# Optimization experiments

Hardware: AMD Instinct MI355X
Metric: run time of the kernel (lower is better)

## Reference

```python
import jax, jax.numpy as jnp
from jax import lax

D_MODEL = 1024
BATCH = 8
SEQ = 4096
DEPTH = 2
DEC_BATCH = 16
DEC_SEQ = 32
PAST_LEN = 1024

EXPAND = 2
MIX_WIDTH = EXPAND * D_MODEL
N_A_LAYERS = DEPTH // 2
N_B_LAYERS = DEPTH - N_A_LAYERS
RWKV_HEAD = 64
RWKV_HEADS = MIX_WIDTH // RWKV_HEAD
DECAY_RANK = 64
ICLR_RANK = 64
SB_HEAD = 128
SB_HEADS = MIX_WIDTH // SB_HEAD
BLOCK_Q = 128
RMS_EPS = 1e-6
GN_EPS = 64e-5
L2_EPS = 1e-12


def rms_norm(x, g):
    xf = x.astype(jnp.float32)
    y = xf * lax.rsqrt(jnp.mean(xf * xf, axis=-1, keepdims=True) + RMS_EPS)
    return y.astype(x.dtype) * g


def ada_modulate(x, c, g, w_ada, b_ada):
    shift, scale, gate = jnp.split(c @ w_ada + b_ada, 3, axis=-1)
    h = rms_norm(x, g) * (1 + scale[:, None]) + shift[:, None]
    return h, gate[:, None]


def l2_normalize(x):
    xf = x.astype(jnp.float32)
    return (xf * lax.rsqrt(jnp.sum(xf * xf, axis=-1, keepdims=True) + L2_EPS)).astype(x.dtype)


def rwkv7_recurrence(r, decay, k, v, kk, a, s0):
    def step(s, inp):
        r_t, w_t, k_t, v_t, kk_t, a_t = inp
        s_kk = jnp.einsum('bhvk,bhk->bhv', s, kk_t)
        s = (s * w_t[:, :, None, :]
             - s_kk[..., None] * (kk_t * a_t)[:, :, None, :]
             + v_t[..., None] * k_t[:, :, None, :])
        return s, jnp.einsum('bhvk,bhk->bhv', s, r_t)
    xs = tuple(jnp.swapaxes(t.astype(jnp.float32), 0, 1) for t in (r, decay, k, v, kk, a))
    s_fin, ys = lax.scan(step, s0.astype(jnp.float32), xs)
    return jnp.swapaxes(ys, 0, 1).astype(v.dtype), s_fin.astype(s0.dtype)


def rwkv7_layer(x, c, shift_prev, s0, norm_g, ada_w, ada_b, w_in, mu_in, mu_w, mu_a,
                w0, w1, w2, a0, a1, a2, k_k, k_a, r_k, ln_g, ln_b, w_out):
    B, T, _ = x.shape
    h, gate = ada_modulate(x, c, norm_g, ada_w, ada_b)
    h_prev = jnp.concatenate([shift_prev[:, None].astype(h.dtype), h[:, :-1]], axis=1)
    dx = h_prev - h
    w_mu = (w_in.reshape(D_MODEL, 4, MIX_WIDTH) * mu_in.T[:, :, None]).reshape(D_MODEL, 4 * MIX_WIDTH)
    proj = jnp.concatenate([h, dx], axis=-1) @ jnp.concatenate([w_in, w_mu], axis=0)
    r, k, v, z = jnp.split(proj, 4, axis=-1)
    xw = h + dx * mu_w
    xa = h + dx * mu_a
    w_log = -jax.nn.softplus(-(w0 + jnp.tanh(xw @ w1) @ w2)) - 0.5
    decay = jnp.exp(-jnp.exp(w_log.astype(jnp.float32)))
    a = jax.nn.sigmoid(a0 + (xa @ a1) @ a2)
    heads = lambda t: t.reshape(B, T, RWKV_HEADS, RWKV_HEAD)
    r, k, v, a, decay = heads(r), heads(k), heads(v), heads(a), heads(decay)
    kk = l2_normalize(k * k_k.reshape(RWKV_HEADS, RWKV_HEAD))
    k = k * (1 + (a - 1) * k_a.reshape(RWKV_HEADS, RWKV_HEAD))
    y, s_new = rwkv7_recurrence(r, decay, k, v, kk, a, s0)
    yf = y.astype(jnp.float32)
    mean = jnp.mean(yf, axis=-1, keepdims=True)
    var = jnp.mean(jnp.square(yf - mean), axis=-1, keepdims=True)
    y = ((yf - mean) * lax.rsqrt(var + GN_EPS)).astype(y.dtype)
    y = y * ln_g.reshape(RWKV_HEADS, RWKV_HEAD) + ln_b.reshape(RWKV_HEADS, RWKV_HEAD)
    y = y + jnp.sum(r * k * r_k, axis=-1, keepdims=True) * v
    y = y.reshape(B, T, MIX_WIDTH) * jax.nn.silu(z)
    return x + gate * (y @ w_out), h[:, -1], s_new


def head_rms(x, g):
    xf = x.astype(jnp.float32)
    y = xf * lax.rsqrt(jnp.mean(xf * xf, axis=-1, keepdims=True) + RMS_EPS)
    return y.astype(x.dtype) * g


def shared_kv(x_mid, kv_norm_g, kv_w, k_gain):
    B, T, _ = x_mid.shape
    k, v = jnp.split(rms_norm(x_mid, kv_norm_g) @ kv_w, 2, axis=-1)
    k = head_rms(k.reshape(B, T, SB_HEADS, SB_HEAD), k_gain)
    return k, v.reshape(B, T, SB_HEADS, SB_HEAD)


def sb_block(q, k, v, q_start):
    Tq, Tk = q.shape[1], k.shape[1]
    z = jnp.einsum('bqhd,bkhd->bhqk', q, k).astype(jnp.float32) * (SB_HEAD ** -0.5)
    q_pos = q_start + jnp.arange(Tq)
    k_pos = jnp.arange(Tk)
    mask = k_pos[None, :] < q_pos[:, None]
    log_stay = jnp.where(mask, jax.nn.log_sigmoid(-z), 0.0)
    tail = lax.cumsum(log_stay, axis=3, reverse=True) - log_stay
    weights = jnp.where(mask, jnp.exp(jax.nn.log_sigmoid(z) + tail), 0.0)
    return jnp.einsum('bhqk,bkhd->bqhd', weights.astype(v.dtype), v)


def sb_sweep(q, k, v, offset):
    T = q.shape[1]
    outs = []
    for s in range(0, T, BLOCK_Q):
        e = min(s + BLOCK_Q, T)
        outs.append(sb_block(q[:, s:e], k[:, :offset + e], v[:, :offset + e], offset + s))
    return jnp.concatenate(outs, axis=1)


def sb_layer(x, c, k_all, v_all, offset, norm_g, ada_w, ada_b, w_in, q_gain, w_out):
    B, T, _ = x.shape
    h, gate = ada_modulate(x, c, norm_g, ada_w, ada_b)
    q, z = jnp.split(h @ w_in, 2, axis=-1)
    q = head_rms(q.reshape(B, T, SB_HEADS, SB_HEAD), q_gain)
    o = sb_sweep(q, k_all, v_all, offset).reshape(B, T, MIX_WIDTH)
    return x + gate * ((o * jax.nn.silu(z)) @ w_out)


def trunk(x, c, past_k, past_v, shift0, wkv0, p):
    new_shift, new_wkv = [], []
    k_new = v_new = k_all = v_all = None
    offset = 0 if past_k is None else past_k.shape[1]
    for layer in range(DEPTH):
        if layer < N_A_LAYERS:
            i = layer
            x, sh, s = rwkv7_layer(
                x, c, shift0[i], wkv0[i], p['a_norm_g'][i], p['a_ada_w'][i], p['a_ada_b'][i],
                p['a_w_in'][i], p['a_mu_in'][i], p['a_mu_w'][i], p['a_mu_a'][i],
                p['a_w0'][i], p['a_w1'][i], p['a_w2'][i], p['a_a0'][i], p['a_a1'][i], p['a_a2'][i],
                p['a_k_k'][i], p['a_k_a'][i], p['a_r_k'][i], p['a_ln_g'][i], p['a_ln_b'][i],
                p['a_w_out'][i])
            new_shift.append(sh)
            new_wkv.append(s)
            if layer == N_A_LAYERS - 1:
                k_new, v_new = shared_kv(x, p['kv_norm_g'], p['kv_w'], p['k_gain'])
                if past_k is None:
                    k_all, v_all = k_new, v_new
                else:
                    k_all = jnp.concatenate([past_k.astype(k_new.dtype), k_new], axis=1)
                    v_all = jnp.concatenate([past_v.astype(v_new.dtype), v_new], axis=1)
        else:
            j = layer - N_A_LAYERS
            x = sb_layer(x, c, k_all, v_all, offset, p['b_norm_g'][j], p['b_ada_w'][j],
                         p['b_ada_b'][j], p['b_w_in'][j], p['b_q_gain'][j], p['b_w_out'][j])
    return x, k_new, v_new, jnp.stack(new_wkv), jnp.stack(new_shift)


def setup_inputs(seed: int = 0) -> dict:
    key = jax.random.key(seed)
    ks = iter(jax.random.split(key, 48))
    f32 = jnp.float32
    nrm = lambda shape, s: jax.random.normal(next(ks), shape, f32) * s
    uni = lambda shape: jax.random.uniform(next(ks), shape, f32)
    D, E, NA, NB = D_MODEL, MIX_WIDTH, N_A_LAYERS, N_B_LAYERS
    return {
        'x_prompt': nrm((BATCH, SEQ, D), 1.0),
        'x_sample': nrm((DEC_BATCH, DEC_SEQ, D), 1.0),
        'cache_k': nrm((DEC_BATCH, PAST_LEN, SB_HEADS, SB_HEAD), 1.0),
        'cache_v': nrm((DEC_BATCH, PAST_LEN, SB_HEADS, SB_HEAD), 1.0),
        'state_wkv': nrm((NA, DEC_BATCH, RWKV_HEADS, RWKV_HEAD, RWKV_HEAD), RWKV_HEAD ** -0.5),
        'state_shift': nrm((NA, DEC_BATCH, D), 1.0),
        'c_prompt': nrm((BATCH, D), 1.0),
        'c_sample': nrm((DEC_BATCH, D), 1.0),
        'a_norm_g': 1.0 + nrm((NA, D), 0.05),
        'a_ada_w': nrm((NA, D, 3 * D), 0.5 * D ** -0.5),
        'a_ada_b': nrm((NA, 3 * D), 0.01),
        'a_w_in': nrm((NA, D, 4 * E), D ** -0.5),
        'a_mu_in': uni((NA, 4, D)),
        'a_mu_w': uni((NA, D)),
        'a_mu_a': uni((NA, D)),
        'a_w0': nrm((NA, E), 0.5),
        'a_w1': nrm((NA, D, DECAY_RANK), D ** -0.5),
        'a_w2': nrm((NA, DECAY_RANK, E), 0.5 * DECAY_RANK ** -0.5),
        'a_a0': nrm((NA, E), 0.5),
        'a_a1': nrm((NA, D, ICLR_RANK), D ** -0.5),
        'a_a2': nrm((NA, ICLR_RANK, E), 0.5 * ICLR_RANK ** -0.5),
        'a_k_k': 0.85 + nrm((NA, E), 0.05),
        'a_k_a': 1.0 + nrm((NA, E), 0.05),
        'a_r_k': nrm((NA, RWKV_HEADS, RWKV_HEAD), 0.1),
        'a_ln_g': 1.0 + nrm((NA, E), 0.05),
        'a_ln_b': nrm((NA, E), 0.01),
        'a_w_out': nrm((NA, E, D), E ** -0.5),
        'kv_norm_g': 1.0 + nrm((D,), 0.05),
        'kv_w': nrm((D, 2 * E), D ** -0.5),
        'k_gain': 1.0 + nrm((SB_HEAD,), 0.05),
        'b_norm_g': 1.0 + nrm((NB, D), 0.05),
        'b_ada_w': nrm((NB, D, 3 * D), 0.5 * D ** -0.5),
        'b_ada_b': nrm((NB, 3 * D), 0.01),
        'b_w_in': nrm((NB, D, 2 * E), D ** -0.5),
        'b_q_gain': 1.0 + nrm((NB, SB_HEAD), 0.05),
        'b_w_out': nrm((NB, E, D), E ** -0.5),
    }


def reference(x_prompt, x_sample, cache_k, cache_v, state_wkv, state_shift, c_prompt, c_sample,
              a_norm_g, a_ada_w, a_ada_b, a_w_in, a_mu_in, a_mu_w, a_mu_a, a_w0, a_w1, a_w2,
              a_a0, a_a1, a_a2, a_k_k, a_k_a, a_r_k, a_ln_g, a_ln_b, a_w_out,
              kv_norm_g, kv_w, k_gain,
              b_norm_g, b_ada_w, b_ada_b, b_w_in, b_q_gain, b_w_out):
    p = dict(a_norm_g=a_norm_g, a_ada_w=a_ada_w, a_ada_b=a_ada_b, a_w_in=a_w_in, a_mu_in=a_mu_in,
             a_mu_w=a_mu_w, a_mu_a=a_mu_a, a_w0=a_w0, a_w1=a_w1, a_w2=a_w2, a_a0=a_a0,
             a_a1=a_a1, a_a2=a_a2, a_k_k=a_k_k, a_k_a=a_k_a, a_r_k=a_r_k, a_ln_g=a_ln_g,
             a_ln_b=a_ln_b, a_w_out=a_w_out, kv_norm_g=kv_norm_g, kv_w=kv_w, k_gain=k_gain,
             b_norm_g=b_norm_g, b_ada_w=b_ada_w, b_ada_b=b_ada_b, b_w_in=b_w_in,
             b_q_gain=b_q_gain, b_w_out=b_w_out)
    bp = x_prompt.shape[0]
    shift0_p = jnp.zeros((N_A_LAYERS, bp, D_MODEL), x_prompt.dtype)
    wkv0_p = jnp.zeros((N_A_LAYERS, bp, RWKV_HEADS, RWKV_HEAD, RWKV_HEAD), x_prompt.dtype)
    y_prompt, k_prompt, v_prompt, wkv_prompt, shift_prompt = trunk(
        x_prompt, c_prompt, None, None, shift0_p, wkv0_p, p)
    y_sample, k_sample, v_sample, wkv_sample, shift_sample = trunk(
        x_sample, c_sample, cache_k, cache_v, state_shift, state_wkv, p)
    return (y_prompt, y_sample, k_prompt, v_prompt, wkv_prompt, shift_prompt,
            k_sample, v_sample, wkv_sample, shift_sample)
```

## Files before the change

kernel.hip:

```cpp
#include <hip/hip_runtime.h>
#include <hip/hip_cooperative_groups.h>
#include <cstdio>
namespace cg = cooperative_groups;

typedef unsigned short u16;
typedef short bf16x8 __attribute__((ext_vector_type(8)));
typedef short s16x4 __attribute__((ext_vector_type(4)));
typedef float f32x4 __attribute__((ext_vector_type(4)));
typedef float f32x2 __attribute__((ext_vector_type(2)));
typedef __bf16 bf16x2_t __attribute__((ext_vector_type(2)));

#define DEV __device__ __forceinline__

#define NTOK 33280
#define TP 32768
#define NTHREADS 512

#define OFF_Y_P 0
#define OFF_Y_S 33554432
#define OFF_K_P 34078720
#define OFF_V_P 101187584
#define OFF_WKV_P 168296448
#define OFF_SH_P 169345024
#define OFF_K_S 169353216
// ... 153 lines not shown
    } else {                                                                           \
      if ((kt) * 64 >= 1024) {                                                         \
        float h_[8], q_[8]; unpack8(a_, h_); unpack8(p_, q_);                          \
        dst.x = pack2(q_[0] - h_[0], q_[1] - h_[1]); dst.y = pack2(q_[2] - h_[2], q_[3] - h_[3]); \
        dst.z = pack2(q_[4] - h_[4], q_[5] - h_[5]); dst.w = pack2(q_[6] - h_[6], q_[7] - h_[7]); \
      } else dst = a_;                                                                 \
    }                                                                                  \
  }

#define G_STORE(stage, kt)                                                             \
  {                                                                                    \
    char* sA_ = smem + (stage) * GEMM_STAGE_BYTES; char* sB_ = sA_ + 32768;            \
    uint4 v_;                                                                          \
    G_XFORM(v_, ra0, rp0, kt); *(uint4*)(sA_ + woffA0) = v_;                           \
    G_XFORM(v_, ra1, ra0, kt); *(uint4*)(sA_ + woffA1) = v_;                           \
    G_XFORM(v_, ra2, ra1, kt); *(uint4*)(sA_ + woffA2) = v_;                           \
    G_XFORM(v_, ra3, ra2, kt); *(uint4*)(sA_ + woffA3) = v_;                           \
    *(uint4*)(sB_ + woffB) = rb0; *(uint4*)(sB_ + woffB + 64 * 128) = rb1;             \
  }

  G_LOAD(0);
  G_STORE(0, 0);
  __syncthreads();
  const int rsw = (fr >> 1) & 7;
  for (int kt = 0; kt < nk; ++kt) {
    const int st = kt & 1;
    if (kt + 1 < nk) G_LOAD(kt + 1);
    __builtin_amdgcn_sched_barrier(0);
    {
      const char* sA = smem + st * GEMM_STAGE_BYTES;
      const char* sB = sA + 32768;
#pragma unroll
      for (int kk = 0; kk < 2; ++kk) {
        bf16x8 af[4], bfr[4];
        const int cho = ((kk * 4 + fq) ^ rsw) << 4;
#pragma unroll
        for (int i = 0; i < 4; ++i) af[i] = *(const bf16x8*)(sA + (wr * 64 + i * 16 + fr) * 128 + cho);
#pragma unroll
        for (int j = 0; j < 4; ++j) bfr[j] = *(const bf16x8*)(sB + (wc * 64 + j * 16 + fr) * 128 + cho);
#pragma unroll
        for (int i = 0; i < 4; ++i)
#pragma unroll
          for (int j = 0; j < 4; ++j) acc[i][j] = __builtin_amdgcn_mfma_f32_16x16x32_bf16(bfr[j], af[i], acc[i][j], 0, 0, 0);
      }
    }
    if (kt + 1 < nk) G_STORE(st ^ 1, kt + 1);
    __syncthreads();
  }
#undef G_LOAD
#undef G_XFORM
#undef G_STORE
}


#define G2_STAGE_BYTES 32768
#define G2_MU_OFF (3 * G2_STAGE_BYTES)
DEV int g2_swz(int row) { return (0x78 >> (2 * ((row >> 2) & 3))) & 3; }
template <int AMODE>
DEV void gemm_main256(f32x4 (&acc)[8][4], const u16* __restrict__ A, int lda, const u16* __restrict__ Bt, int ldb, int nk64,
                      int m0, int n0, const float* __restrict__ mu, const u16* __restrict__ SH, char* smem) {
  const int tid = threadIdx.x, lane = tid & 63, wid = tid >> 6, wr = wid >> 2, wc = wid & 3, fr = lane & 15, fq = lane >> 4;
  const int nk = nk64 * 2;
  const int lrow2 = 2 * (tid >> 2), lch = tid & 3;
#pragma unroll
  for (int i = 0; i < 8; ++i)
#pragma unroll
    for (int j = 0; j < 4; ++j) acc[i][j] = (f32x4){0.f, 0.f, 0.f, 0.f};
  const u16* pa0 = A + (size_t)(m0 + lrow2) * lda + lch * 8;
  const u16* pp0 = nullptr;
  if (AMODE != 0) pp0 = seq_start(m0 + lrow2) ? SH + seq_of(m0 + lrow2) * 1024 + lch * 8 : pa0 - lda;
  const u16* pb0 = Bt + (size_t)(n0 + lrow2) * ldb + lch * 8;
  const int woff0 = (lrow2 + 0) * 64 + ((lch ^ g2_swz(lrow2 + 0)) << 4);
  const int woff1 = (lrow2 + 1) * 64 + ((lch ^ g2_swz(lrow2 + 1)) << 4);
  const float* muL = (const float*)(smem + G2_MU_OFF);
  if (AMODE == 1) {
    if (tid < 256) *(float4*)(smem + G2_MU_OFF + tid * 16) = *(const float4*)(mu + tid * 4);
  }
  uint4 xa0, xa1, xp, xb0, xb1;
  uint4 ya0, ya1, yp, yb0, yb1;
  xp = yp = make_uint4(0, 0, 0, 0);

#define K_LOAD(S, kt)                                                                  \
  {                                                                                    \
    const int k0_ = (kt) * 32;                                                         \
    S##a0 = *(const uint4*)(pa0 + k0_); S##a1 = *(const uint4*)(pa0 + lda + k0_);      \
    if (AMODE == 1) S##p = *(const uint4*)(pp0 + k0_);                                 \
    S##b0 = *(const uint4*)(pb0 + k0_); S##b1 = *(const uint4*)(pb0 + ldb + k0_);      \
  }
#define K_XFORM(dst, a_, p_)                                                           \
  {                                                                                    \
    if (AMODE == 0) dst = a_;                                                          \
    else {                                                                             \
      float h_[8], q_[8]; unpack8(a_, h_); unpack8(p_, q_);                            \
      dst.x = pack2(h_[0] + mu0.x * (q_[0] - h_[0]), h_[1] + mu0.y * (q_[1] - h_[1])); \
      dst.y = pack2(h_[2] + mu0.z * (q_[2] - h_[2]), h_[3] + mu0.w * (q_[3] - h_[3])); \
      dst.z = pack2(h_[4] + mu1.x * (q_[4] - h_[4]), h_[5] + mu1.y * (q_[5] - h_[5])); \
      dst.w = pack2(h_[6] + mu1.z * (q_[6] - h_[6]), h_[7] + mu1.w * (q_[7] - h_[7])); \
    }                                                                                  \
  }
#define K_STORE(S, stage, kt)                                                          \
  {                                                                                    \
    char* sA_ = smem + (stage) * G2_STAGE_BYTES; char* sB_ = sA_ + 16384;              \
    uint4 v_; float4 mu0, mu1;                                                         \
    if (AMODE == 1) { mu0 = *(const float4*)(muL + (kt) * 32 + lch * 8); mu1 = *(const float4*)(muL + (kt) * 32 + lch * 8 + 4); } \
    K_XFORM(v_, S##a0, S##p); *(uint4*)(sA_ + woff0) = v_;                             \
    K_XFORM(v_, S##a1, S##a0); *(uint4*)(sA_ + woff1) = v_;                            \
    *(uint4*)(sB_ + woff0) = S##b0; *(uint4*)(sB_ + woff1) = S##b1;                    \
  }
#define K_COMPUTE_HALF(stage, i0)                                                      \
  {                                                                                    \
    const char* sA_ = smem + (stage) * G2_STAGE_BYTES;                                 \
    _Pragma("unroll") for (int i = (i0); i < (i0) + 4; ++i) {                          \
      const bf16x8 af = *(const bf16x8*)(sA_ + (wr * 128 + i * 16 + fr) * 64 + cho);   \
      _Pragma("unroll") for (int j = 0; j < 4; ++j) acc[i][j] = __builtin_amdgcn_mfma_f32_16x16x32_bf16(bfr[j], af, acc[i][j], 0, 0, 0); \
    }                                                                                  \
  }
#define K_LOAD_B(stage)                                                                \
  {                                                                                    \
    const char* sB_ = smem + (stage) * G2_STAGE_BYTES + 16384;                         \
    _Pragma("unroll") for (int j = 0; j < 4; ++j) bfr[j] = *(const bf16x8*)(sB_ + (wc * 64 + j * 16 + fr) * 64 + cho); \
  }
#define K_ITER(kt, L, S)                                                               \
  {                                                                                    \
    K_LOAD(L, min((kt) + 2, nk - 1));                                                  \
    __builtin_amdgcn_sched_barrier(0);                                                 \
    bf16x8 bfr[4];                                                                     \
    K_LOAD_B(cu);                                                                      \
    K_COMPUTE_HALF(cu, 0);                                                             \
    __builtin_amdgcn_sched_barrier(0);                                                 \
    K_STORE(S, nx, min((kt) + 1, nk - 1));                                             \
    __builtin_amdgcn_sched_barrier(0);                                                 \
    if (AMODE == 1) K_LOAD_B(cu);                                                      \
    K_COMPUTE_HALF(cu, 4);                                                             \
    __syncthreads();                                                                   \
    cu = nx; nx = (nx == 2) ? 0 : nx + 1;                                              \
  }
  const int cho = (fq ^ g2_swz(fr)) << 4;
  if (AMODE == 1) __syncthreads();
  K_LOAD(x, 0);
  K_LOAD(y, 1);
  K_STORE(x, 0, 0);
  __syncthreads();
  int cu = 0, nx = 1;
  for (int kt = 0; kt < nk; kt += 2) {
    K_ITER(kt, x, y);
    K_ITER(kt + 1, y, x);
  }
#undef K_LOAD
#undef K_XFORM
#undef K_STORE
#undef K_COMPUTE_HALF
#undef K_LOAD_B
#undef K_ITER
}

DEV void transpose_tile(const float* __restrict__ src, int N, int k0, int n0, const float* __restrict__ scale, u16* __restrict__ dst,
                        int dstride, int drow0, int dcol0, char* smem) {
  float* tile = (float*)smem;
  const int tid = threadIdx.x;
#pragma unroll
  for (int i = 0; i < 2; ++i) {
    int kl = (tid >> 4) + 32 * i, n4 = (tid & 15) * 4;
    float4 v = *(const float4*)(src + (size_t)(k0 + kl) * N + n0 + n4);
    float s = scale ? scale[k0 + kl] : 1.0f;
    tile[kl * 65 + n4 + 0] = v.x * s; tile[kl * 65 + n4 + 1] = v.y * s;
    tile[kl * 65 + n4 + 2] = v.z * s; tile[kl * 65 + n4 + 3] = v.w * s;
  }
  __syncthreads();
  {
    int nl = tid >> 3, k8 = (tid & 7) * 8;
    uint4 o;
    o.x = pack2(tile[(k8 + 0) * 65 + nl], tile[(k8 + 1) * 65 + nl]);
    o.y = pack2(tile[(k8 + 2) * 65 + nl], tile[(k8 + 3) * 65 + nl]);
    o.z = pack2(tile[(k8 + 4) * 65 + nl], tile[(k8 + 5) * 65 + nl]);
    o.w = pack2(tile[(k8 + 6) * 65 + nl], tile[(k8 + 7) * 65 + nl]);
    *(uint4*)(dst + (size_t)(drow0 + n0 + nl) * dstride + dcol0 + k0 + k8) = o;
  }
  __syncthreads();
}

DEV void phase_prep(const Params& p, char* smem) {
  const int tid = threadIdx.x;
  char* ws = p.ws;
  if (blockIdx.x < 96) {
    float* cL = (float*)smem;
    float* red = (float*)(smem + 98304);
    for (int e = tid; e < 24 * 256; e += NTHREADS) {
      int s = e >> 8, k4 = (e & 255) * 4;
      float4 v = s < 8 ? *(const float4*)(p.in[I_CP] + s * 1024 + k4) : *(const float4*)(p.in[I_CS] + (s - 8) * 1024 + k4);
      *(float4*)(cL + s * 1024 + k4) = v;
    }
    __syncthreads();
    for (int item = blockIdx.x; item < 96; item += gridDim.x) {
      const int l = item / 48, j0 = (item % 48) * 64;
      const float* W = (l == 0 ? p.in[I_AADAW] : p.in[I_BADAW]);
      const float* bias = (l == 0 ? p.in[I_AADAB] : p.in[I_BADAB]);
      const int col = tid & 63, kg = tid >> 6;
      float acc[24];
#pragma unroll
      for (int s = 0; s < 24; ++s) acc[s] = 0.f;
      for (int k = kg * 128; k < kg * 128 + 128; ++k) {
        float w = W[(size_t)k * 3072 + j0 + col];
#pragma unroll
        for (int s = 0; s < 24; ++s) acc[s] += cL[s * 1024 + k] * w;
      }
#pragma unroll
      for (int s = 0; s < 24; ++s) red[(kg * 24 + s) * 64 + col] = acc[s];
      __syncthreads();
      float* mod = (float*)(ws + WS_MOD);
      for (int e = tid; e < 24 * 64; e += NTHREADS) {
        int s = e >> 6, c = e & 63;
        float t = bias[j0 + c];
#pragma unroll
        for (int g = 0; g < 8; ++g) t += red[(g * 24 + s) * 64 + c];
        mod[(size_t)(l * 24 + s) * 3072 + j0 + c] = t;
      }
      __syncthreads();
    }
  }
  if (blockIdx.x == 0) for (int e = tid; e < 1024; e += NTHREADS) ((unsigned*)(ws + WS_CTR))[e] = 0u;
  if (blockIdx.x == gridDim.x - 1) {
    u16* SH = (u16*)(ws + WS_SH);
    for (int e = tid; e < 24 * 1024; e += NTHREADS) {
      int s = e >> 10, k = e & 1023;
      float v = s < 8 ? 0.f : p.in[I_SSH][(s - 8) * 1024 + k];
      SH[e] = (u16)(pack2(v, 0.f) & 0xffff);
    }
  }
  const int NT_TOTAL = 2048 + 512 + 1024 + 1024 + 512 + 32 + 32 + 64;
  for (int t = blockIdx.x; t < NT_TOTAL; t += gridDim.x) {
    const float* src; int K, N; u16* dst; int dstride, drow0 = 0, dcol0 = 0; const float* scale = nullptr; int tt = t;
    if (tt < 2048) { src = p.in[I_AWIN]; K = 1024; N = 8192; dst = (u16*)(ws + WS_WT_IN); dstride = 1024; }
    else if ((tt -= 2048) < 512) { src = p.in[I_AWOUT]; K = 2048; N = 1024; dst = (u16*)(ws + WS_WT_OUTA); dstride = 2048; }
    else if ((tt -= 512) < 1024) { src = p.in[I_KVW]; K = 1024; N = 4096; dst = (u16*)(ws + WS_WT_KV); dstride = 1024; }
    else if ((tt -= 1024) < 1024) { src = p.in[I_BWIN]; K = 1024; N = 4096; dst = (u16*)(ws + WS_WT_INB); dstride = 1024; }
    else if ((tt -= 1024) < 512) { src = p.in[I_BWOUT]; K = 2048; N = 1024; dst = (u16*)(ws + WS_WT_OUTB); dstride = 2048; }
    else if ((tt -= 512) < 32) { src = p.in[I_AW2]; K = 64; N = 2048; dst = (u16*)(ws + WS_W2T); dstride = 64; }
    else if ((tt -= 32) < 32) { src = p.in[I_AA2]; K = 64; N = 2048; dst = (u16*)(ws + WS_A2T); dstride = 64; }
    else {
      tt -= 32;
      int job = tt >> 4; tt &= 15;
      K = 1024; N = 64; dst = (u16*)(ws + WS_L1T); dstride = 2048;
      src = (job < 2) ? p.in[I_AW1] : p.in[I_AA1];
      drow0 = (job < 2) ? 0 : 64;
      if (job & 1) { dcol0 = 1024; scale = (job < 2) ? p.in[I_AMUW] : p.in[I_AMUA]; }
    }
    const int ntn = N / 64;
    const int kt = tt / ntn, nt = tt % ntn;
    transpose_tile(src, N, kt * 64, nt * 64, scale, dst, dstride, drow0, dcol0, smem);
  }
}

DEV void phase_norm0(const Params& p) {
  const int lane = threadIdx.x & 63, wid = threadIdx.x >> 6;
  const float* mod = (const float*)(p.ws + WS_MOD);
  u16* H0 = (u16*)(p.ws + WS_H0);
  const float* g = p.in[I_ANG];
  for (int t = blockIdx.x * 8 + wid; t < NTOK; t += gridDim.x * 8) {
    const float* x = t < TP ? p.in[I_XP] + (size_t)t * 1024 : p.in[I_XS] + (size_t)(t - TP) * 1024;
    const int s = seq_of(t);
    const float* md = mod + (size_t)s * 3072;
    float4 v[4];
    float ss = 0.f;
#pragma unroll
    for (int i = 0; i < 4; ++i) {
      v[i] = *(const float4*)(x + lane * 4 + 256 * i);
      ss += v[i].x * v[i].x + v[i].y * v[i].y + v[i].z * v[i].z + v[i].w * v[i].w;
    }
    ss = wave_sum(ss);
    const float rstd = rsqrtf(ss * (1.0f / 1024.0f) + 1e-6f);
    bool last = t < TP ? ((t & 4095) == 4095) : (((t - TP) & 31) == 31);
    float* so = t < TP ? p.out + OFF_SH_P + (t >> 12) * 1024 : p.out + OFF_SH_S + ((t - TP) >> 5) * 1024;
#pragma unroll
    for (int i = 0; i < 4; ++i) {
      const int c = lane * 4 + 256 * i;
      float4 gg = *(const float4*)(g + c), sh = *(const float4*)(md + c), sc = *(const float4*)(md + 1024 + c);
      float4 h;
      h.x = v[i].x * rstd * gg.x * (1.f + sc.x) + sh.x;
      h.y = v[i].y * rstd * gg.y * (1.f + sc.y) + sh.y;
      h.z = v[i].z * rstd * gg.z * (1.f + sc.z) + sh.z;
      h.w = v[i].w * rstd * gg.w * (1.f + sc.w) + sh.w;
      uint2 o; o.x = pack2(h.x, h.y); o.y = pack2(h.z, h.w);
      *(uint2*)(H0 + (size_t)t * 1024 + c) = o;
      if (last) *(float4*)(so + c) = h;
    }
  }
}

DEV void phase_proj0_lora(const Params& p, char* smem) {
  const int tid = threadIdx.x, lane = tid & 63, wid = tid >> 6, fr = lane & 15, fq = lane >> 4;
  const int wr = wid >> 1, wc = wid & 1;
  char* ws = p.ws;
  const u16* H0 = (const u16*)(ws + WS_H0);
  const u16* SH = (const u16*)(ws + WS_SH);
  u16* T = (u16*)(ws + WS_T);
  const int xcc0 = xcc_id();
  int nxt;
  f32x4 acc[4][4];
  for (int ls = 0; ls < 8; ++ls) {
  const int xcd = (xcc0 + ls) & 7;
  unsigned* ctr = sched_ctr(p, 0, xcd);
  for (int li = sched_first(ctr, smem); li < 17; li = sched_commit(nxt, smem)) {
    nxt = sched_prefetch(ctr);
    const int lmt = xcd + 8 * li;
    if (lmt >= 130) continue;
    const int m0 = lmt * 256;
// ... 97 lines not shown
    if (item < 256) { h = item & 31; tok0 = (item >> 5) * 4096; nsteps = 4096; sinit = nullptr; sout = p.out + OFF_WKV_P + (size_t)item * 4096; }
    else { int it = item - 256; h = it & 31; tok0 = TP + (it >> 5) * 32; nsteps = 32; sinit = p.in[I_SWKV] + (size_t)it * 4096; sout = p.out + OFF_WKV_S + (size_t)it * 4096; }
    const int nch = (nsteps + 63) >> 6;
    const int col0 = h * 64 + c8;
    float ckk[8], cka[8], crk[8], clg[8], clb[8];
    {
      float4 t0, t1;
      t0 = *(const float4*)(p.in[I_AKK] + col0); t1 = *(const float4*)(p.in[I_AKK] + col0 + 4);
      ckk[0] = t0.x; ckk[1] = t0.y; ckk[2] = t0.z; ckk[3] = t0.w; ckk[4] = t1.x; ckk[5] = t1.y; ckk[6] = t1.z; ckk[7] = t1.w;
      t0 = *(const float4*)(p.in[I_AKA] + col0); t1 = *(const float4*)(p.in[I_AKA] + col0 + 4);
      cka[0] = t0.x; cka[1] = t0.y; cka[2] = t0.z; cka[3] = t0.w; cka[4] = t1.x; cka[5] = t1.y; cka[6] = t1.z; cka[7] = t1.w;
      t0 = *(const float4*)(p.in[I_ARK] + col0); t1 = *(const float4*)(p.in[I_ARK] + col0 + 4);
      crk[0] = t0.x; crk[1] = t0.y; crk[2] = t0.z; crk[3] = t0.w; crk[4] = t1.x; crk[5] = t1.y; crk[6] = t1.z; crk[7] = t1.w;
      t0 = *(const float4*)(p.in[I_ALNG] + col0); t1 = *(const float4*)(p.in[I_ALNG] + col0 + 4);
      clg[0] = t0.x; clg[1] = t0.y; clg[2] = t0.z; clg[3] = t0.w; clg[4] = t1.x; clg[5] = t1.y; clg[6] = t1.z; clg[7] = t1.w;
      t0 = *(const float4*)(p.in[I_ALNB] + col0); t1 = *(const float4*)(p.in[I_ALNB] + col0 + 4);
      clb[0] = t0.x; clb[1] = t0.y; clb[2] = t0.z; clb[3] = t0.w; clb[4] = t1.x; clb[5] = t1.y; clb[6] = t1.z; clb[7] = t1.w;
    }
    float s0[4], s1[4];
    if (sinit) {
      float4 a = *(const float4*)(sinit + (2 * rp) * 64 + kc * 4), b = *(const float4*)(sinit + (2 * rp + 1) * 64 + kc * 4);
      s0[0] = a.x; s0[1] = a.y; s0[2] = a.z; s0[3] = a.w; s1[0] = b.x; s1[1] = b.y; s1[2] = b.z; s1[3] = b.w;
    } else {
#pragma unroll
      for (int j = 0; j < 4; ++j) { s0[j] = 0.f; s1[j] = 0.f; }
    }
    uint4 cr, ck, cv, cz, cw, ca;
#define SCAN_LOAD(c)                                                                   \
    {                                                                                  \
      const int tl_ = (c) * 64 + tt;                                                   \
      if (tl_ < nsteps) {                                                              \
        const size_t o_ = (size_t)(tok0 + tl_) * 2048 + col0;                          \
        cr = *(const uint4*)(gR + o_); ck = *(const uint4*)(gK + o_); cv = *(const uint4*)(gV + o_); \
        cz = *(const uint4*)(gZ + o_); cw = *(const uint4*)(gW + o_); ca = *(const uint4*)(gA + o_); \
      } else { cr = ck = cv = cz = cw = ca = make_uint4(0, 0, 0, 0); }                 \
    }
    SCAN_LOAD(0);
    for (int c = 0; c < nch; ++c) {
      uint4 zc = cz;
      {
        float r[8], k[8], v[8], lw[8], a[8];
        unpack8(cr, r); unpack8(ck, k); unpack8(cv, v); unpack8(cw, lw); unpack8(ca, a);
        float kkv[8], kp[8], w[8], bon = 0.f, ss = 0.f, kr = 0.f;
#pragma unroll
        for (int j = 0; j < 8; ++j) {
          kkv[j] = k[j] * ckk[j]; ss += kkv[j] * kkv[j];
          kp[j] = k[j] * (1.f + (a[j] - 1.f) * cka[j]);
          bon += r[j] * kp[j] * crk[j];
          kr += r[j] * kp[j];
          w[j] = __expf(lw[j]);
        }
        ss = red8(ss); bon = red8(bon); kr = red8(kr);
        const float inv = rsqrtf(ss + 1e-12f);
        float bb[8], br = 0.f;
#pragma unroll
        for (int j = 0; j < 8; ++j) { kkv[j] *= inv; bb[j] = kkv[j] * a[j]; br += bb[j] * r[j]; }
        br = red8(br);
        float* d;
        d = Lkk + tt * 64 + c8;
        *(float4*)d = make_float4(kkv[0], kkv[1], kkv[2], kkv[3]); *(float4*)(d + 4) = make_float4(kkv[4], kkv[5], kkv[6], kkv[7]);
        d = Lb + tt * 64 + c8;
        *(float4*)d = make_float4(bb[0], bb[1], bb[2], bb[3]); *(float4*)(d + 4) = make_float4(bb[4], bb[5], bb[6], bb[7]);
        d = Lw + tt * 64 + c8;
        *(float4*)d = make_float4(w[0], w[1], w[2], w[3]); *(float4*)(d + 4) = make_float4(w[4], w[5], w[6], w[7]);
        d = Lk + tt * 64 + c8;
        *(float4*)d = make_float4(kp[0], kp[1], kp[2], kp[3]); *(float4*)(d + 4) = make_float4(kp[4], kp[5], kp[6], kp[7]);
        d = Lwr + tt * 64 + c8;
        *(float4*)d = make_float4(w[0] * r[0], w[1] * r[1], w[2] * r[2], w[3] * r[3]);
        *(float4*)(d + 4) = make_float4(w[4] * r[4], w[5] * r[5], w[6] * r[6], w[7] * r[7]);
        d = Lv + tt * 64 + c8;
        *(float4*)d = make_float4(v[0], v[1], v[2], v[3]); *(float4*)(d + 4) = make_float4(v[4], v[5], v[6], v[7]);
        if ((tid & 7) == 0) { Lbon[tt] = bon; *(float2*)(Lsc + tt * 2) = make_float2(br, kr); }
      }
      __syncthreads();
      if (c + 1 < nch) SCAN_LOAD(c + 1);
      {
        const int nT = min(64, nsteps - c * 64);
        const float* pk = Lkk + kc * 4; const float* pw = Lw + kc * 4; const float* pb = Lb + kc * 4;
        const float* pkp = Lk + kc * 4; const float* pwr = Lwr + kc * 4; const float* pv = Lv + rp * 2;
        float* py = LY + rp * 2;
#define SCAN_LD(S, o)                                                                  \
        S##kk = *(const float4*)(pk + (o)); S##w = *(const float4*)(pw + (o)); S##b = *(const float4*)(pb + (o)); \
        S##k = *(const float4*)(pkp + (o)); S##wr = *(const float4*)(pwr + (o)); S##v = *(const float2*)(pv + (o)); \
        S##sc = *(const float2*)(Lsc + ((o) >> 5));
#define SCAN_STEP(S, o)                                                                \
        {                                                                              \
          float d0 = s0[0] * S##kk.x + s0[1] * S##kk.y + s0[2] * S##kk.z + s0[3] * S##kk.w;  \
          float d1 = s1[0] * S##kk.x + s1[1] * S##kk.y + s1[2] * S##kk.z + s1[3] * S##kk.w;  \
          float e0 = s0[0] * S##wr.x + s0[1] * S##wr.y + s0[2] * S##wr.z + s0[3] * S##wr.w;  \
          float e1 = s1[0] * S##wr.x + s1[1] * S##wr.y + s1[2] * S##wr.z + s1[3] * S##wr.w;  \
          d0 += dppf<0xB1>(d0); d1 += dppf<0xB1>(d1); e0 += dppf<0xB1>(e0); e1 += dppf<0xB1>(e1);       \
          d0 += dppf<0x4E>(d0); d1 += dppf<0x4E>(d1); e0 += dppf<0x4E>(e0); e1 += dppf<0x4E>(e1);       \
          d0 += dppf<0x141>(d0); d1 += dppf<0x141>(d1); e0 += dppf<0x141>(e0); e1 += dppf<0x141>(e1);   \
          d0 += dppf<0x140>(d0); d1 += dppf<0x140>(d1); e0 += dppf<0x140>(e0); e1 += dppf<0x140>(e1);   \
          s0[0] = s0[0] * S##w.x + (S##v.x * S##k.x - d0 * S##b.x);                    \
          s0[1] = s0[1] * S##w.y + (S##v.x * S##k.y - d0 * S##b.y);                    \
          s0[2] = s0[2] * S##w.z + (S##v.x * S##k.z - d0 * S##b.z);                    \
          s0[3] = s0[3] * S##w.w + (S##v.x * S##k.w - d0 * S##b.w);                    \
          s1[0] = s1[0] * S##w.x + (S##v.y * S##k.x - d1 * S##b.x);                    \
          s1[1] = s1[1] * S##w.y + (S##v.y * S##k.y - d1 * S##b.y);                    \
          s1[2] = s1[2] * S##w.z + (S##v.y * S##k.z - d1 * S##b.z);                    \
          s1[3] = s1[3] * S##w.w + (S##v.y * S##k.w - d1 * S##b.w);                    \
          if (kc == 0) *(float2*)(py + (o)) = make_float2(e0 - d0 * S##sc.x + S##v.x * S##sc.y, e1 - d1 * S##sc.x + S##v.y * S##sc.y); \
        }
        float4 Akk, Aw, Ab, Ak, Awr, Bkk, Bw, Bb, Bk, Bwr; float2 Av, Asc, Bv, Bsc;
        SCAN_LD(A, 0);
        for (int t = 0; t < nT; t += 2) {
          SCAN_LD(B, (t + 1) * 64);
          SCAN_STEP(A, t * 64);
          SCAN_LD(A, (t + 2) * 64);
          SCAN_STEP(B, (t + 1) * 64);
        }
#undef SCAN_LD
#undef SCAN_STEP
      }
      __syncthreads();
      {
        const int tl = c * 64 + tt;
        if (tl < nsteps) {
          float y[8], z[8];
          float4 a = *(const float4*)(LY + tt * 64 + c8), b = *(const float4*)(LY + tt * 64 + c8 + 4);
          y[0] = a.x; y[1] = a.y; y[2] = a.z; y[3] = a.w; y[4] = b.x; y[5] = b.y; y[6] = b.z; y[7] = b.w;
          float sm = y[0] + y[1] + y[2] + y[3] + y[4] + y[5] + y[6] + y[7];
          sm = red8(sm);
          const float mean = sm * (1.f / 64.f);
          float vs = 0.f;
#pragma unroll
          for (int j = 0; j < 8; ++j) { y[j] -= mean; vs += y[j] * y[j]; }
          vs = red8(vs);
          const float rstd = rsqrtf(vs * (1.f / 64.f) + 64e-5f);
          const float bon = Lbon[tt];
          float4 va = *(const float4*)(Lv + tt * 64 + c8), vb = *(const float4*)(Lv + tt * 64 + c8 + 4);
          float vv[8] = {va.x, va.y, va.z, va.w, vb.x, vb.y, vb.z, vb.w};
          unpack8(zc, z);
          float o[8];
#pragma unroll
          for (int j = 0; j < 8; ++j) {
            float t = y[j] * rstd * clg[j] + clb[j] + bon * vv[j];
            o[j] = t * z[j] * sigmoidf_(z[j]);
          }
          uint4 ov; ov.x = pack2(o[0], o[1]); ov.y = pack2(o[2], o[3]); ov.z = pack2(o[4], o[5]); ov.w = pack2(o[6], o[7]);
          *(uint4*)(YG + (size_t)(tok0 + tl) * 2048 + col0) = ov;
        }
      }
      __syncthreads();
    }
#undef SCAN_LOAD
    *(float4*)(sout + (2 * rp) * 64 + kc * 4) = make_float4(s0[0], s0[1], s0[2], s0[3]);
    *(float4*)(sout + (2 * rp + 1) * 64 + kc * 4) = make_float4(s1[0], s1[1], s1[2], s1[3]);
  }
}

template <int LAYER>
DEV void phase_outproj(const Params& p, char* smem) {
  const int tid = threadIdx.x, lane = tid & 63, wid = tid >> 6, wr = wid >> 1, wc = wid & 1, fr = lane & 15, fq = lane >> 4;
  char* ws = p.ws;
  const u16* A = (const u16*)(ws + 6 * SLOT);
  const u16* Bt = (const u16*)(ws + (LAYER == 0 ? WS_WT_OUTA : WS_WT_OUTB));
  const float* mod = (const float*)(ws + WS_MOD) + (size_t)LAYER * 24 * 3072;
  float* xmid = (float*)(ws + 0 * SLOT);
  f32x4 acc[4][4];
  const int xcc0 = xcc_id();
  int nxt;
  for (int ls = 0; ls < 8; ++ls) {
  const int xcd = (xcc0 + ls) & 7;
  unsigned* ctr = sched_ctr(p, LAYER == 0 ? 1 : 3, xcd);
  for (int li = sched_first(ctr, smem); li < 130; li = sched_commit(nxt, smem)) {
    nxt = sched_prefetch(ctr);
    const int item = 130 * xcd + li;
    const int m0 = (item >> 3) * 256, n0 = (item & 7) * 128;
    gemm_main<0>(acc, A, 2048, Bt, 2048, 32, m0, n0, nullptr, nullptr, smem);
#pragma unroll
    for (int i = 0; i < 4; ++i) {
      const int m = m0 + wr * 64 + i * 16 + fr;
      const float* gate = mod + (size_t)seq_of(m) * 3072 + 2048;
#pragma unroll
      for (int j = 0; j < 4; ++j) {
        const int n = n0 + wc * 64 + j * 16 + fq * 4;
        float4 g4 = *(const float4*)(gate + n);
        f32x4 v = acc[i][j];
        if (LAYER == 0) {
          const float* xr = m < TP ? p.in[I_XP] + (size_t)m * 1024 : p.in[I_XS] + (size_t)(m - TP) * 1024;
          float4 x4 = *(const float4*)(xr + n);
          *(float4*)(xmid + (size_t)m * 1024 + n) = make_float4(x4.x + g4.x * v[0], x4.y + g4.y * v[1], x4.z + g4.z * v[2], x4.w + g4.w * v[3]);
        } else {
          float4 x4 = *(const float4*)(xmid + (size_t)m * 1024 + n);
          float* yo = m < TP ? p.out + OFF_Y_P + (size_t)m * 1024 : p.out + OFF_Y_S + (size_t)(m - TP) * 1024;
          *(float4*)(yo + n) = make_float4(x4.x + g4.x * v[0], x4.y + g4.y * v[1], x4.z + g4.z * v[2], x4.w + g4.w * v[3]);
        }
      }
    }
  }
}
}

DEV void phase_norm1(const Params& p) {
  const int lane = threadIdx.x & 63, wid = threadIdx.x >> 6;
  const float* mod = (const float*)(p.ws + WS_MOD) + (size_t)24 * 3072;
  const float* xmid = (const float*)(p.ws + 0 * SLOT);
  u16* AKV = (u16*)(p.ws + 1 * SLOT);
  u16* AQ = AKV + (size_t)NTOK * 1024;
  const float* gkv = p.in[I_KVNG];
  const float* gb = p.in[I_BNG];
  for (int t = blockIdx.x * 8 + wid; t < NTOK; t += gridDim.x * 8) {
    const float* x = xmid + (size_t)t * 1024;
    const float* md = mod + (size_t)seq_of(t) * 3072;
    float4 v[4];
    float ss = 0.f;
#pragma unroll
    for (int i = 0; i < 4; ++i) {
      v[i] = *(const float4*)(x + lane * 4 + 256 * i);
      ss += v[i].x * v[i].x + v[i].y * v[i].y + v[i].z * v[i].z + v[i].w * v[i].w;
    }
    ss = wave_sum(ss);
    const float rstd = rsqrtf(ss * (1.0f / 1024.0f) + 1e-6f);
#pragma unroll
    for (int i = 0; i < 4; ++i) {
      const int c = lane * 4 + 256 * i;
      float4 g1 = *(const float4*)(gkv + c), g2 = *(const float4*)(gb + c), sh = *(const float4*)(md + c), sc = *(const float4*)(md + 1024 + c);
      float xn0 = v[i].x * rstd, xn1 = v[i].y * rstd, xn2 = v[i].z * rstd, xn3 = v[i].w * rstd;
      uint2 o;
      o.x = pack2(xn0 * g1.x, xn1 * g1.y); o.y = pack2(xn2 * g1.z, xn3 * g1.w);
      *(uint2*)(AKV + (size_t)t * 1024 + c) = o;
      o.x = pack2(xn0 * g2.x * (1.f + sc.x) + sh.x, xn1 * g2.y * (1.f + sc.y) + sh.y);
      o.y = pack2(xn2 * g2.z * (1.f + sc.z) + sh.z, xn3 * g2.w * (1.f + sc.w) + sh.w);
      *(uint2*)(AQ + (size_t)t * 1024 + c) = o;
    }
  }
}

#define QSCALE (0.08838834764831845f * 1.4426950408889634f)
DEV void phase_proj1(const Params& p, char* smem) {
  const int tid = threadIdx.x, lane = tid & 63, wid = tid >> 6, wr = wid >> 2, wc = wid & 3, fr = lane & 15, fq = lane >> 4;
  char* ws = p.ws;
  const u16* AKV = (const u16*)(ws + 1 * SLOT);
  const u16* AQ = AKV + (size_t)NTOK * 1024;
  u16* KB = (u16*)(ws + 2 * SLOT);
  u16* VB = (u16*)(ws + 3 * SLOT);
  u16* QB = (u16*)(ws + 4 * SLOT);
  u16* ZS = (u16*)(ws + 5 * SLOT);
  f32x4 acc[8][4];
  float* red = (float*)smem;
  const int xcc0 = xcc_id();
  int nxt;
  for (int ls = 0; ls < 8; ++ls) {
  const int xcd = (xcc0 + ls) & 7;
  unsigned* ctr = sched_ctr(p, 2, xcd);
  for (int li = sched_first(ctr, smem); li < 520; li = sched_commit(nxt, smem)) {
    nxt = sched_prefetch(ctr);
    const int mt = li >> 2, t = 4 * xcd + (li & 3);
    const int isq = t >> 4, nt = t & 15;
    const int m0 = mt * 256, n0 = nt * 256;
    gemm_main256<0>(acc, isq ? AQ : AKV, 1024, (const u16*)(ws + (isq ? WS_WT_INB : WS_WT_KV)), 1024, 16, m0, n0, nullptr, nullptr, smem);
    if (nt < 8) {
#pragma unroll
      for (int i = 0; i < 8; ++i) {
        float ss = 0.f;
#pragma unroll
        for (int j = 0; j < 4; ++j) ss += acc[i][j][0] * acc[i][j][0] + acc[i][j][1] * acc[i][j][1] + acc[i][j][2] * acc[i][j][2] + acc[i][j][3] * acc[i][j][3];
        red[(wr * 128 + i * 16 + fr) * 16 + wc * 4 + fq] = ss;
      }
      __syncthreads();
      const float* gain = isq ? p.in[I_BQG] : p.in[I_KGAIN];
#pragma unroll
      for (int i = 0; i < 8; ++i) {
        const int row = wr * 128 + i * 16 + fr, m = m0 + row;
        float4 ra = *(const float4*)(red + row * 16 + (wc >> 1) * 8), rb = *(const float4*)(red + row * 16 + (wc >> 1) * 8 + 4);
        float tot = ra.x + ra.y + ra.z + ra.w + rb.x + rb.y + rb.z + rb.w;
        float rs = rsqrtf(tot * (1.f / 128.f) + 1e-6f);
        if (isq) rs *= QSCALE;
#pragma unroll
        for (int j = 0; j < 4; ++j) {
          const int d = (wc & 1) * 64 + j * 16 + fq * 4, n = n0 + wc * 64 + j * 16 + fq * 4;
          float4 g4 = *(const float4*)(gain + d);
          f32x4 v = acc[i][j];
          float o0 = v[0] * rs * g4.x, o1 = v[1] * rs * g4.y, o2 = v[2] * rs * g4.z, o3 = v[3] * rs * g4.w;
          uint2 o; o.x = pack2(o0, o1); o.y = pack2(o2, o3);
          if (isq) {
            *(uint2*)(QB + (size_t)m * 2048 + n) = o;
          } else {
            *(uint2*)(KB + (size_t)m * 2048 + n) = o;
            float* ko = m < TP ? p.out + OFF_K_P + (size_t)m * 2048 : p.out + OFF_K_S + (size_t)(m - TP) * 2048;
            *(float4*)(ko + n) = make_float4(o0, o1, o2, o3);
          }
        }
      }
      __syncthreads();
    } else {
#pragma unroll
      for (int i = 0; i < 8; ++i) {
        const int m = m0 + wr * 128 + i * 16 + fr;
#pragma unroll
        for (int j = 0; j < 4; ++j) {
          const int n = n0 - 2048 + wc * 64 + j * 16 + fq * 4;
          f32x4 v = acc[i][j];
          if (isq) {
            float o0 = v[0] * sigmoidf_(v[0]), o1 = v[1] * sigmoidf_(v[1]), o2 = v[2] * sigmoidf_(v[2]), o3 = v[3] * sigmoidf_(v[3]);
            uint2 o; o.x = pack2(o0, o1); o.y = pack2(o2, o3);
            *(uint2*)(ZS + (size_t)m * 2048 + n) = o;
          } else {
            uint2 o; o.x = pack2(v[0], v[1]); o.y = pack2(v[2], v[3]);
            *(uint2*)(VB + (size_t)m * 2048 + n) = o;
            float* vo = m < TP ? p.out + OFF_V_P + (size_t)m * 2048 : p.out + OFF_V_S + (size_t)(m - TP) * 2048;
            *(float4*)(vo + n) = make_float4(v[0], v[1], v[2], v[3]);
          }
        }
      }
    }
  }
}
}

DEV unsigned off_b(unsigned row, unsigned ch) { return 256u * row + 16u * (ch ^ (((row & 3) << 2) | ((row >> 2) & 3))); }

DEV void phase_attn(const Params& p, char* smem) {
  const int tid = threadIdx.x, lane = tid & 63, w = tid >> 6, fr = lane & 15, fq = lane >> 4;
  char* ws = p.ws;
  const u16* KB = (const u16*)(ws + 2 * SLOT);
  const u16* VB = (const u16*)(ws + 3 * SLOT);
  const u16* QB = (const u16*)(ws + 4 * SLOT);
  const u16* ZS = (const u16*)(ws + 5 * SLOT);
  u16* OG = (u16*)(ws + 6 * SLOT);
  const int lrow = tid >> 4, lch = tid & 15;
  const unsigned lw0 = off_b(lrow, lch), lw1 = off_b(lrow + 32, lch);
  const int tq = (lane & 15) >> 2, tp = lane & 3;

  for (int item = blockIdx.x; item < 4096 + 256; item += gridDim.x) {
    int b, h, nq, qpos0, tokq0, ntiles, nkeys, tokk0; bool sample;
    if (item < 4096) {
      const int qblk = 31 - (item >> 7), bh = item & 127;
      b = bh >> 4; h = bh & 15; nq = 128; qpos0 = qblk * 128; tokq0 = b * 4096 + qpos0; ntiles = 2 * qblk + 2; nkeys = qpos0 + 128; tokk0 = b * 4096; sample = false;
    } else {
      const int bh = item - 4096;
      b = bh >> 4; h = bh & 15; nq = 32; qpos0 = 1024; tokq0 = TP + b * 32; ntiles = 17; nkeys = 1056; tokk0 = TP + b * 32 - 1024; sample = true;
    }
    const bool wactive = (w * 16) < nq;
    int* dflag = (int*)(smem + 65536);
    __syncthreads();
    if (lane == 0) dflag[w] = wactive ? 0 : 1;
    bool wdone = !wactive;
    const int qp = qpos0 + w * 16 + fr;
    const int qwmax = qpos0 + w * 16 + 15;
    bf16x8 qf[4];
#pragma unroll
    for (int ks = 0; ks < 4; ++ks) {
      if (wactive) qf[ks] = *(const bf16x8*)(QB + (size_t)(tokq0 + w * 16 + fr) * 2048 + h * 128 + ks * 32 + fq * 8);
      else qf[ks] = (bf16x8){0, 0, 0, 0, 0, 0, 0, 0};
    }
    f32x4 O[8];
#pragma unroll
    for (int dt = 0; dt < 8; ++dt) O[dt] = (f32x4){0, 0, 0, 0};
    float carry = 0.f;

    uint4 lk0, lk1, lv0, lv1;
#define ATT_LOAD(kb)                                                                                  \
    {                                                                                                 \
      const int kx0_ = (kb) * 64 + lrow, kx1_ = kx0_ + 32;                                            \
      if (sample && (kb) < 16) {                                                                      \
        const float* ck_ = p.in[I_CK] + ((size_t)(b * 1024 + kx0_) * 16 + h) * 128 + lch * 8;         \
        const float* cv_ = p.in[I_CV] + ((size_t)(b * 1024 + kx0_) * 16 + h) * 128 + lch * 8;         \
        float4 a_ = *(const float4*)ck_, b_ = *(const float4*)(ck_ + 4);                              \
        float4 c_ = *(const float4*)(ck_ + 32 * 2048), d_ = *(const float4*)(ck_ + 32 * 2048 + 4);    \
        lk0 = make_uint4(pack2(a_.x, a_.y), pack2(a_.z, a_.w), pack2(b_.x, b_.y), pack2(b_.z, b_.w)); \
        lk1 = make_uint4(pack2(c_.x, c_.y), pack2(c_.z, c_.w), pack2(d_.x, d_.y), pack2(d_.z, d_.w)); \
        a_ = *(const float4*)cv_; b_ = *(const float4*)(cv_ + 4);                                     \
        c_ = *(const float4*)(cv_ + 32 * 2048); d_ = *(const float4*)(cv_ + 32 * 2048 + 4);           \
        lv0 = make_uint4(pack2(a_.x, a_.y), pack2(a_.z, a_.w), pack2(b_.x, b_.y), pack2(b_.z, b_.w)); \
        lv1 = make_uint4(pack2(c_.x, c_.y), pack2(c_.z, c_.w), pack2(d_.x, d_.y), pack2(d_.z, d_.w)); \
      } else {                                                                                        \
        const size_t o0_ = (size_t)(tokk0 + kx0_) * 2048 + h * 128 + lch * 8;                         \
        const size_t o1_ = o0_ + (size_t)32 * 2048;                                                   \
        if (kx0_ < nkeys) { lk0 = *(const uint4*)(KB + o0_); lv0 = *(const uint4*)(VB + o0_); }       \
        else { lk0 = make_uint4(0, 0, 0, 0); lv0 = lk0; }                                             \
        if (kx1_ < nkeys) { lk1 = *(const uint4*)(KB + o1_); lv1 = *(const uint4*)(VB + o1_); }       \
        else { lk1 = make_uint4(0, 0, 0, 0); lv1 = lk1; }                                             \
      }                                                                                               \
    }
#define ATT_STORE(st)                                                                                 \
    {                                                                                                 \
      char* sK_ = smem + (st) * 32768; char* sV_ = sK_ + 16384;                                       \
      *(uint4*)(sK_ + lw0) = lk0; *(uint4*)(sK_ + lw1) = lk1;                                         \
      *(uint4*)(sV_ + lw0) = lv0; *(uint4*)(sV_ + lw1) = lv1;                                         \
    }
    ATT_LOAD(ntiles - 1);
    ATT_STORE(0);
    __syncthreads();
    for (int it = 0; it < ntiles; ++it) {
      const int kb = ntiles - 1 - it, st = it & 1;
      if (it + 1 < ntiles) ATT_LOAD(kb - 1);
      if (!wdone && kb * 64 < qwmax) {
        const char* sK = smem + st * 32768;
        const char* sV = sK + 16384;
        f32x4 S[4];
#pragma unroll
        for (int mt = 0; mt < 4; ++mt) S[mt] = (f32x4){0, 0, 0, 0};
#pragma unroll
        for (int ks = 0; ks < 4; ++ks)
#pragma unroll
          for (int mt = 0; mt < 4; ++mt) {
            bf16x8 a = *(const bf16x8*)(sK + off_b(mt * 16 + fr, ks * 4 + fq));
            S[mt] = __builtin_amdgcn_mfma_f32_16x16x32_bf16(a, qf[ks], S[mt], 0, 0, 0);
          }
        bf16x8 wf[2];
        {
          float ee[4][4], tot[4], hi[4];
#pragma unroll
// ... 137 lines not shown
```

Before: 4.442 ms.

## Add direct global-to-LDS 4-stage GEMM and retile out-projection to 256x256

Adds a GEMM mainloop that uses global_load_lds to copy A/B tiles straight into LDS through a 4-stage ring with vmcnt-based waits. It replaces the register-staged loads in the KV/Q projection and in the bulk of the out-projection. The out-projection moves from 256x128 tiles to 256x256 tiles, with the remaining 256-row strip handled by a separate tail pass on new scheduler counters. The aim is to cut VGPR staging and improve operand reuse, at the cost of relying on the new scheduler counters (5, 6) being initialised and on the LDS stage size being large enough for four stages.

```diff
diff --git a/kernel.hip b/kernel.hip
--- a/kernel.hip
+++ b/kernel.hip
@@ -329,6 +329,64 @@
 #undef K_COMPUTE_HALF
 #undef K_LOAD_B
 #undef K_ITER
+}
+
+
+#define GD_NST 4
+DEV void gemm_main256_dma(f32x4 (&acc)[8][4], const u16* __restrict__ A, int lda, const u16* __restrict__ Bt, int ldb, int nk64,
+                          int m0, int n0, char* smem) {
+  const int tid = threadIdx.x, lane = tid & 63, wid = tid >> 6, wr = wid >> 2, wc = wid & 3, fr = lane & 15, fq = lane >> 4;
+  const int nk = nk64 * 2;
+#pragma unroll
+  for (int i = 0; i < 8; ++i)
+#pragma unroll
+    for (int j = 0; j < 4; ++j) acc[i][j] = (f32x4){0.f, 0.f, 0.f, 0.f};
+  const int prow = 16 * wid + (lane >> 2);
+  const int pch = (lane & 3) ^ g2_swz(prow);
+  const u16* srcA = A + (size_t)(m0 + prow) * lda + pch * 8;
+  const u16* srcB = Bt + (size_t)(n0 + prow) * ldb + pch * 8;
+  const size_t a128 = (size_t)128 * lda, b128 = (size_t)128 * ldb;
+  char* ldsw = smem + (16 * wid) * 64;
+#define D_FILL(kt, stage)                                                              \
+  {                                                                                    \
+    const int k0_ = (kt) * 32;                                                         \
+    char* d_ = ldsw + (stage) * G2_STAGE_BYTES;                                        \
+    __builtin_amdgcn_global_load_lds((const unsigned*)(srcA + k0_), (unsigned*)(d_), 16, 0, 0);               \
+    __builtin_amdgcn_global_load_lds((const unsigned*)(srcA + a128 + k0_), (unsigned*)(d_ + 8192), 16, 0, 0); \
+    __builtin_amdgcn_global_load_lds((const unsigned*)(srcB + k0_), (unsigned*)(d_ + 16384), 16, 0, 0);       \
+    __builtin_amdgcn_global_load_lds((const unsigned*)(srcB + b128 + k0_), (unsigned*)(d_ + 16384 + 8192), 16, 0, 0); \
+  }
+  const int cho = (fq ^ g2_swz(fr)) << 4;
+  __syncthreads();
+  D_FILL(0, 0);
+  D_FILL(min(1, nk - 1), 1);
+  D_FILL(min(2, nk - 1), 2);
+  int cu = 0, fill = 3;
+  for (int kt = 0; kt < nk; ++kt) {
+    asm volatile("s_waitcnt vmcnt(8)" ::: "memory");
+    asm volatile("s_waitcnt lgkmcnt(0)" ::: "memory");
+    __builtin_amdgcn_s_barrier();
+    D_FILL(min(kt + 3, nk - 1), fill);
+    {
+      const char* sA_ = smem + cu * G2_STAGE_BYTES;
+      const char* sB_ = sA_ + 16384;
+      bf16x8 bfr[4];
+#pragma unroll
+      for (int j = 0; j < 4; ++j) bfr[j] = *(const bf16x8*)(sB_ + (wc * 64 + j * 16 + fr) * 64 + cho);
+#pragma unroll
+      for (int i = 0; i < 8; ++i) {
+        const bf16x8 af = *(const bf16x8*)(sA_ + (wr * 128 + i * 16 + fr) * 64 + cho);
+#pragma unroll
+        for (int j = 0; j < 4; ++j) acc[i][j] = __builtin_amdgcn_mfma_f32_16x16x32_bf16(bfr[j], af, acc[i][j], 0, 0, 0);
+      }
+    }
+    cu = (cu == GD_NST - 1) ? 0 : cu + 1;
+    fill = (fill == GD_NST - 1) ? 0 : fill + 1;
+  }
+  asm volatile("s_waitcnt vmcnt(0)" ::: "memory");
+  asm volatile("s_waitcnt lgkmcnt(0)" ::: "memory");
+  __builtin_amdgcn_s_barrier();
+#undef D_FILL
 }
 
 DEV void transpose_tile(const float* __restrict__ src, int N, int k0, int n0, const float* __restrict__ scale, u16* __restrict__ dst,
@@ -732,7 +790,50 @@
 }
 
 template <int LAYER>
-DEV void phase_outproj(const Params& p, char* smem) {
+DEV void outproj_store(const Params& p, const float* mod, float* xmid, int m, int n, f32x4 v) {
+  const float* gate = mod + (size_t)seq_of(m) * 3072 + 2048;
+  float4 g4 = *(const float4*)(gate + n);
+  if (LAYER == 0) {
+    const float* xr = m < TP ? p.in[I_XP] + (size_t)m * 1024 : p.in[I_XS] + (size_t)(m - TP) * 1024;
+    float4 x4 = *(const float4*)(xr + n);
+    *(float4*)(xmid + (size_t)m * 1024 + n) = make_float4(x4.x + g4.x * v[0], x4.y + g4.y * v[1], x4.z + g4.z * v[2], x4.w + g4.w * v[3]);
+  } else {
+    float4 x4 = *(const float4*)(xmid + (size_t)m * 1024 + n);
+    float* yo = m < TP ? p.out + OFF_Y_P + (size_t)m * 1024 : p.out + OFF_Y_S + (size_t)(m - TP) * 1024;
+    *(float4*)(yo + n) = make_float4(x4.x + g4.x * v[0], x4.y + g4.y * v[1], x4.z + g4.z * v[2], x4.w + g4.w * v[3]);
+  }
+}
+
+template <int LAYER>
+DEV void phase_outproj_main(const Params& p, char* smem) {
+  const int tid = threadIdx.x, lane = tid & 63, wid = tid >> 6, wr = wid >> 2, wc = wid & 3, fr = lane & 15, fq = lane >> 4;
+  char* ws = p.ws;
+  const u16* A = (const u16*)(ws + 6 * SLOT);
+  const u16* Bt = (const u16*)(ws + (LAYER == 0 ? WS_WT_OUTA : WS_WT_OUTB));
+  const float* mod = (const float*)(ws + WS_MOD) + (size_t)LAYER * 24 * 3072;
+  float* xmid = (float*)(ws + 0 * SLOT);
+  f32x4 acc[8][4];
+  const int xcc0 = xcc_id();
+  int nxt;
+  for (int ls = 0; ls < 8; ++ls) {
+    const int xcd = (xcc0 + ls) & 7;
+    unsigned* ctr = sched_ctr(p, LAYER == 0 ? 1 : 3, xcd);
+    for (int li = sched_first(ctr, smem); li < 64; li = sched_commit(nxt, smem)) {
+      nxt = sched_prefetch(ctr);
+      const int item = 64 * xcd + li;
+      const int m0 = (item >> 2) * 256, n0 = (item & 3) * 256;
+      gemm_main256_dma(acc, A, 2048, Bt, 2048, 32, m0, n0, smem);
+#pragma unroll
+      for (int i = 0; i < 8; ++i)
+#pragma unroll
+        for (int j = 0; j < 4; ++j)
+          outproj_store<LAYER>(p, mod, xmid, m0 + wr * 128 + i * 16 + fr, n0 + wc * 64 + j * 16 + fq * 4, acc[i][j]);
+    }
+  }
+}
+
+template <int LAYER>
+DEV void phase_outproj_tail(const Params& p, char* smem) {
   const int tid = threadIdx.x, lane = tid & 63, wid = tid >> 6, wr = wid >> 1, wc = wid & 1, fr = lane & 15, fq = lane >> 4;
   char* ws = p.ws;
   const u16* A = (const u16*)(ws + 6 * SLOT);
@@ -743,35 +844,26 @@
   const int xcc0 = xcc_id();
   int nxt;
   for (int ls = 0; ls < 8; ++ls) {
-  const int xcd = (xcc0 + ls) & 7;
-  unsigned* ctr = sched_ctr(p, LAYER == 0 ? 1 : 3, xcd);
-  for (int li = sched_first(ctr, smem); li < 130; li = sched_commit(nxt, smem)) {
-    nxt = sched_prefetch(ctr);
-    const int item = 130 * xcd + li;
-    const int m0 = (item >> 3) * 256, n0 = (item & 7) * 128;
-    gemm_main<0>(acc, A, 2048, Bt, 2048, 32, m0, n0, nullptr, nullptr, smem);
-#pragma unroll
-    for (int i = 0; i < 4; ++i) {
-      const int m = m0 + wr * 64 + i * 16 + fr;
-      const float* gate = mod + (size_t)seq_of(m) * 3072 + 2048;
-#pragma unroll
-      for (int j = 0; j < 4; ++j) {
-        const int n = n0 + wc * 64 + j * 16 + fq * 4;
-        float4 g4 = *(const float4*)(gate + n);
-        f32x4 v = acc[i][j];
-        if (LAYER == 0) {
-          const float* xr = m < TP ? p.in[I_XP] + (size_t)m * 1024 : p.in[I_XS] + (size_t)(m - TP) * 1024;
-          float4 x4 = *(const float4*)(xr + n);
-          *(float4*)(xmid + (size_t)m * 1024 + n) = make_float4(x4.x + g4.x * v[0], x4.y + g4.y * v[1], x4.z + g4.z * v[2], x4.w + g4.w * v[3]);
-        } else {
-          float4 x4 = *(const float4*)(xmid + (size_t)m * 1024 + n);
-          float* yo = m < TP ? p.out + OFF_Y_P + (size_t)m * 1024 : p.out + OFF_Y_S + (size_t)(m - TP) * 1024;
-          *(float4*)(yo + n) = make_float4(x4.x + g4.x * v[0], x4.y + g4.y * v[1], x4.z + g4.z * v[2], x4.w + g4.w * v[3]);
-        }
-      }
-    }
-  }
-}
+    const int xcd = (xcc0 + ls) & 7;
+    unsigned* ctr = sched_ctr(p, LAYER == 0 ? 5 : 6, xcd);
+    for (int li = sched_first(ctr, smem); li < 2; li = sched_commit(nxt, smem)) {
+      nxt = sched_prefetch(ctr);
+      const int item = 2 * xcd + li;
+      const int m0 = (128 + (item >> 3)) * 256, n0 = (item & 7) * 128;
+      gemm_main<0>(acc, A, 2048, Bt, 2048, 32, m0, n0, nullptr, nullptr, smem);
+#pragma unroll
+      for (int i = 0; i < 4; ++i)
+#pragma unroll
+        for (int j = 0; j < 4; ++j)
+          outproj_store<LAYER>(p, mod, xmid, m0 + wr * 64 + i * 16 + fr, n0 + wc * 64 + j * 16 + fq * 4, acc[i][j]);
+    }
+  }
+}
+
+template <int LAYER>
+DEV void phase_outproj(const Params& p, char* smem) {
+  phase_outproj_tail<LAYER>(p, smem);
+  phase_outproj_main<LAYER>(p, smem);
 }
 
 DEV void phase_norm1(const Params& p) {
@@ -831,7 +923,7 @@
     const int mt = li >> 2, t = 4 * xcd + (li & 3);
     const int isq = t >> 4, nt = t & 15;
     const int m0 = mt * 256, n0 = nt * 256;
-    gemm_main256<0>(acc, isq ? AQ : AKV, 1024, (const u16*)(ws + (isq ? WS_WT_INB : WS_WT_KV)), 1024, 16, m0, n0, nullptr, nullptr, smem);
+    gemm_main256_dma(acc, isq ? AQ : AKV, 1024, (const u16*)(ws + (isq ? WS_WT_INB : WS_WT_KV)), 1024, 16, m0, n0, smem);
     if (nt < 8) {
 #pragma unroll
       for (int i = 0; i < 8; ++i) {
```

Result: faster. 4.229 ms (-4.8%).
